# Kernel tuning notes

Measured on AMD Instinct MI355X. Metric: run time of the kernel, lower is better.

Reference implementation:

```python
import math
import jax
import jax.numpy as jnp
from jax import lax
import numpy as np

D_MODEL = 1024
BATCH = 32
SEQ = 2048
DEPTH = 2

CTX_LEN = 256
GRID_W = 64

GLA_HEADS = 6
GLA_DK = 32
GLA_DV = 64
GLA_GATE_RANK = 16
GLA_TAU = 16.0
GLA_CHUNK = 64
NAT_HEADS = 4
NAT_DH = 64
NAT_WIN_R = 8
NAT_WIN_C = 16
RW_HEADS = 6
RW_DH = 64
RW_DECAY_RANK = 64
RW_A_RANK = 64
RW_GATE_RANK = 128
RW_GN_EPS = 64e-5
RW_DECAY_SCALE = math.exp(-0.5)

ROPE_BASE = 10000.0
LN_EPS = 1e-5

GLA_QK = GLA_HEADS * GLA_DK
GLA_V = GLA_HEADS * GLA_DV
NAT_W = NAT_HEADS * NAT_DH
RW_W = RW_HEADS * RW_DH
MIX_WIDTH = GLA_V + NAT_W + RW_W
FFN_HIDDEN = ((8 * D_MODEL + 3 * 256 - 1) // (3 * 256)) * 256

GLA_SIZES = (GLA_QK, GLA_QK, GLA_V, GLA_V, 2 * GLA_GATE_RANK)
NAT_SIZES = (NAT_W, NAT_W, NAT_W)
RW_SIZES = (RW_W, RW_W, RW_W, 2 * RW_DECAY_RANK, 2 * RW_A_RANK, RW_GATE_RANK)
GLA_COLS = 2 * GLA_QK + 2 * GLA_V + 2 * GLA_GATE_RANK
NAT_COLS = 3 * NAT_W
RW_COLS = 3 * RW_W + 2 * RW_DECAY_RANK + 2 * RW_A_RANK + RW_GATE_RANK
IN_COLS = GLA_COLS + NAT_COLS + RW_COLS


def split_cols(t, sizes):
    return jnp.split(t, [int(s) for s in np.cumsum(sizes)[:-1]], axis=-1)


def layer_norm(x, w, b):
    xf = x.astype(jnp.float32)
    mu = jnp.mean(xf, axis=-1, keepdims=True)
    var = jnp.mean(jnp.square(xf - mu), axis=-1, keepdims=True)
    return (xf - mu) * lax.rsqrt(var + LN_EPS) * w.astype(jnp.float32) + b.astype(jnp.float32)


def rms_norm(x, w):
    xf = x.astype(jnp.float32)
    return xf * lax.rsqrt(jnp.mean(jnp.square(xf), axis=-1, keepdims=True) + LN_EPS) * w.astype(jnp.float32)


def group_norm_heads(x, w, b):
    xf = x.astype(jnp.float32)
    mu = jnp.mean(xf, axis=-1, keepdims=True)
    var = jnp.mean(jnp.square(xf - mu), axis=-1, keepdims=True)
    y = (xf - mu) * lax.rsqrt(var + RW_GN_EPS)
    return y * w.reshape(RW_HEADS, RW_DH).astype(jnp.float32) + b.reshape(RW_HEADS, RW_DH).astype(jnp.float32)


def ada_modulation(cvec, w_mod, b_mod):
    m = jax.nn.silu(cvec) @ w_mod + b_mod
    return jnp.split(m, 6, axis=-1)


def axial_rope_tables(n_tok, dim):
    t = jnp.arange(n_tok, dtype=jnp.int32)
    row = (t // GRID_W).astype(jnp.float32)
    col = (t % GRID_W).astype(jnp.float32)
    n_freq = dim // 4
    inv = ROPE_BASE ** (-jnp.arange(n_freq, dtype=jnp.float32) / n_freq)
    ang = jnp.concatenate([row[:, None] * inv, col[:, None] * inv], axis=-1)
    return jnp.cos(ang), jnp.sin(ang)


def apply_rope(x, cos, sin):
    xf = x.astype(jnp.float32)
    x1, x2 = xf[..., 0::2], xf[..., 1::2]
    c, s = cos[:, None, :], sin[:, None, :]
    return jnp.stack([x1 * c - x2 * s, x1 * s + x2 * c], axis=-1).reshape(x.shape)


def gla_chunked(q, k, v, logd, s0, with_out=True):
    B, H, L, DK = q.shape
    DV = v.shape[-1]
    C = GLA_CHUNK
    N = L // C
    q, k, v = (t.astype(jnp.float32).reshape(B, H, N, C, t.shape[-1]) for t in (q, k, v))
    b = jnp.cumsum(logd.astype(jnp.float32).reshape(B, H, N, C, DK), axis=3)
    b_last = b[:, :, :, -1]
    chunk_kv = jnp.einsum('bhnck,bhncv->bhnkv', k * jnp.exp(b_last[:, :, :, None] - b), v)

    def step(S, inp):
        dec, kv = inp
        return dec[..., None] * S + kv, S

    s_final, s_start = lax.scan(step, s0, (jnp.moveaxis(jnp.exp(b_last), 2, 0), jnp.moveaxis(chunk_kv, 2, 0)))
    if not with_out:
        return None, s_final
    q_e = q * jnp.exp(b)
    k_e = k * jnp.exp(-b)
    lower = jnp.tril(jnp.ones((C, C), dtype=bool))
    att = jnp.where(lower, jnp.einsum('bhnik,bhnjk->bhnij', q_e, k_e), 0.0)
    o = (jnp.einsum('bhnij,bhnjv->bhniv', att, v)
         + jnp.einsum('bhnik,bhnkv->bhniv', q_e, jnp.moveaxis(s_start, 0, 2)))
    return o.reshape(B, H, L, DV), s_final


def gla_two_way(q, k, v, logd2, s0f, s0b, with_out=True):
    of, sf = gla_chunked(q, k, v, logd2[0], s0f, with_out)
    rev = lambda t: jnp.flip(t, axis=2)
    ob, sb = gla_chunked(rev(q), rev(k), rev(v), rev(logd2[1]), s0b, with_out)
    o = of + rev(ob) if with_out else None
    return o, sf, sb


def gla_group(parts_l, parts_c, gate_up, gate_b, norm_w, rope, ctx_out):
    def prep(parts, rope_tab):
        q, k, v, g, dn = parts
        B, L, _ = q.shape
        q = q.reshape(B, L, GLA_HEADS, GLA_DK)
        k = k.reshape(B, L, GLA_HEADS, GLA_DK)
        if rope_tab is not None:
            q = apply_rope(q, *rope_tab)
            k = apply_rope(k, *rope_tab)
        z = jnp.einsum('blgr,grk->gblk', dn.reshape(B, L, 2, GLA_GATE_RANK), gate_up) + gate_b[:, None, None, :]
        logd = jax.nn.log_sigmoid(z.astype(jnp.float32)) / GLA_TAU
        logd = logd.reshape(2, B, L, GLA_HEADS, GLA_DK).transpose(0, 1, 3, 2, 4)
        bhld = lambda t: jnp.swapaxes(t, 1, 2)
        return (bhld(q) * GLA_DK ** -0.5, bhld(k), bhld(v.reshape(B, L, GLA_HEADS, GLA_DV)), logd, g)

    def readout(o, g):
        o = jnp.swapaxes(o, 1, 2)
        B, L = o.shape[:2]
        gate = jax.nn.silu(g.reshape(B, L, GLA_HEADS, GLA_DV).astype(jnp.float32))
        return (rms_norm(o, norm_w) * gate).reshape(B, L, GLA_V)

    qc, kc, vc, dc, gc = prep(parts_c, None)
    s0 = jnp.zeros((qc.shape[0], GLA_HEADS, GLA_DK, GLA_DV), jnp.float32)
    oc, sf, sb = gla_two_way(qc, kc, vc, dc, s0, s0, ctx_out)
    ql, kl, vl, dl, gl = prep(parts_l, rope)
    ol, _, _ = gla_two_way(ql, kl, vl, dl, sf, sb)
    return readout(ol, gl), (readout(oc, gc) if ctx_out else None)


def nat_group(parts_l, parts_c, rpb, ctx_out):
    ql, kl, vl = (t.reshape(t.shape[0], t.shape[1], NAT_HEADS, NAT_DH) for t in parts_l)
    qc, kc, vc = (t.reshape(t.shape[0], t.shape[1], NAT_HEADS, NAT_DH) for t in parts_c)
    B, L = ql.shape[:2]
    R = L // GRID_W
    KR = min(NAT_WIN_R, R)
    KC = NAT_WIN_C
    scale = NAT_DH ** -0.5
    r_idx = jnp.arange(R)
    rows = jnp.clip(r_idx - KR // 2, 0, R - KR)[:, None] + jnp.arange(KR)[None, :]
    cq = jnp.arange(GRID_W)
    col0 = jnp.clip(cq - KC // 2, 0, GRID_W - KC)
    in_win = (cq[None, :] >= col0[:, None]) & (cq[None, :] < col0[:, None] + KC)
    dr = rows - r_idx[:, None] + NAT_WIN_R - 1
    dc = jnp.clip(cq[None, :] - cq[:, None], -(KC - 1), KC - 1) + KC - 1
    bias = rpb[:, dr][:, :, :, dc].transpose(0, 1, 3, 2, 4)

    qg = ql.reshape(B, R, GRID_W, NAT_HEADS, NAT_DH)
    kg = kl.reshape(B, R, GRID_W, NAT_HEADS, NAT_DH)[:, rows]
    vg = vl.reshape(B, R, GRID_W, NAT_HEADS, NAT_DH)[:, rows]
    s_loc = jnp.einsum('brqhd,brkwhd->bhrqkw', qg, kg).astype(jnp.float32) * scale + bias
    s_loc = jnp.where(in_win[:, None, :], s_loc, -jnp.inf)
    s_ctx = jnp.einsum('brqhd,bchd->bhrqc', qg, kc).astype(jnp.float32) * scale
    n_loc = KR * GRID_W
    s = jnp.concatenate([s_loc.reshape(B, NAT_HEADS, R, GRID_W, n_loc), s_ctx], axis=-1)
    p = jax.nn.softmax(s, axis=-1)
    p_loc = p[..., :n_loc].reshape(B, NAT_HEADS, R, GRID_W, KR, GRID_W)
    o = (jnp.einsum('bhrqkw,brkwhd->brqhd', p_loc, vg.astype(jnp.float32))
         + jnp.einsum('bhrqc,bchd->brqhd', p[..., n_loc:], vc.astype(jnp.float32)))
    out_l = o.reshape(B, L, NAT_W)
    if not ctx_out:
        return out_l, None
    sc = jnp.einsum('bihd,bjhd->bhij', qc, kc).astype(jnp.float32) * scale
    oc = jnp.einsum('bhij,bjhd->bihd', jax.nn.softmax(sc, axis=-1), vc.astype(jnp.float32))
    return out_l, oc.reshape(B, qc.shape[1], NAT_W)


def centred_shift(y, mu):
    pad = jnp.pad(y, ((0, 0), (1, 1), (0, 0)))
    return y + (0.5 * (pad[:, :-2] + pad[:, 2:]) - y) * mu


def rwkv7_scan(r, w, k, v, kk, a, s0):
    def step(S, inp):
        r_t, w_t, k_t, v_t, kk_t, a_t = inp
        sa = jnp.einsum('bhvk,bhk->bhv', S, -kk_t)
        S = (S * w_t[:, :, None, :] + sa[..., None] * (kk_t * a_t)[:, :, None, :]
             + v_t[..., None] * k_t[:, :, None, :])
        return S, jnp.einsum('bhvk,bhk->bhv', S, r_t)

    s_final, o = lax.scan(step, s0, tuple(jnp.moveaxis(t, 1, 0) for t in (r, w, k, v, kk, a)))
    return jnp.moveaxis(o, 0, 1), s_final


def rwkv_group(P_l, P_c, mu, w0, wd2, a0, wa2, wg2, k_k, k_a, r_k, gn_w, gn_b, ctx_out):
    def heads(t):
        return t.reshape(t.shape[:-1] + (RW_HEADS, RW_DH)).astype(jnp.float32)

    def prep(P):
        y = centred_shift(P, mu)
        r, k, v, dd, ad, gd = split_cols(y, RW_SIZES)
        B, L, _ = r.shape
        d = w0[:, None, None] + jnp.einsum('blgr,grc->gblc', jnp.tanh(dd.reshape(B, L, 2, RW_DECAY_RANK)), wd2)
        w = jnp.exp(-RW_DECAY_SCALE * jax.nn.sigmoid(d.astype(jnp.float32)))
        a = jax.nn.sigmoid((a0[:, None, None] + jnp.einsum('blgr,grc->gblc', ad.reshape(B, L, 2, RW_A_RANK), wa2)).astype(jnp.float32))
        g = jax.nn.sigmoid(gd) @ wg2
        kk = heads(k * k_k)
        kk = kk * lax.rsqrt(jnp.sum(kk * kk, axis=-1, keepdims=True) + 1e-12)
        kmod = k[None].astype(jnp.float32) * (1.0 + (a - 1.0) * k_a)
        return heads(r), heads(w), heads(kmod), heads(v), kk, heads(a), g

    def two_way(st, s0f, s0b):
        r, w, k, v, kk, a, _ = st
        of, sf = rwkv7_scan(r, w[0], k[0], v, kk, a[0], s0f)
        rev = lambda t: jnp.flip(t, axis=1)
        ob, sb = rwkv7_scan(rev(r), rev(w[1]), rev(k[1]), rev(v), rev(kk), rev(a[1]), s0b)
        return of + rev(ob), sf, sb

    def readout(o, st):
        r, _, k, v, _, _, g = st
        B, L = o.shape[:2]
# ... rest of the reference not shown
```

## Files before the change

kernel.hip:

```cpp
#include <hip/hip_runtime.h>
#include <hip/hip_cooperative_groups.h>
#include <cstdio>
#include <cstdint>
namespace cg = cooperative_groups;
namespace pg8 {
#define PG8_LAS __attribute__((address_space(3)))
typedef unsigned short bf16_t;
typedef short bf16x8 __attribute__((ext_vector_type(8)));
typedef float f32x4 __attribute__((ext_vector_type(4)));
typedef unsigned u32x4 __attribute__((ext_vector_type(4)));
constexpr int BM = 256, BK = 64, HALF = 128, HTB = HALF * BK * 2  , STAGE_BYTES = 8 * HTB, NXCD = 8, WGM = 8;

__host__ __device__ __forceinline__ int lds_byte(int r, int c) { const int st = (r >> 4) * 2 + (c >> 5), rr = r & 15, cc = c & 31, ob = rr * 64 + cc * 2; return st * 1024 + (ob ^ (((ob >> 9) & 1) << 5)); }
__host__ __device__ __forceinline__ void stage_rc(int b, int& R, int& C) { const int st = b / 1024, sb = b % 1024, swz = sb ^ (((sb >> 9) & 1) << 5); R = (st >> 1) * 16 + swz / 64; C = (st & 1) * 32 + (swz % 64) / 2; }
__host__ __device__ __forceinline__ int perm32(int rho) { const int n = rho >> 4, i = rho & 15; return 8 * (i >> 2) + 4 * n + (i & 3); }

struct Unit { int pm, pn; };
struct Gemm { const bf16_t* A; const bf16_t* Bt; int M, N, K; };

struct StaticOrder {
    int nM, nN, nwg, G, c;
    __host__ __device__ void init(int M, int N, int G_, int c_) { nM = M / BM; nN = N / BM; nwg = nM * nN; G = G_; c = c_; }
    __host__ __device__ bool next(int i, Unit& u) const {
        const long L = (long)i * G + c; if (L >= nwg) return false;
// ... 234 lines not shown
#define MIXMASK 3
#endif
#ifndef ROLEMASK
#define ROLEMASK 15
#endif
#ifndef PHMASK
#define PHMASK 0xffff
#endif
constexpr int NTHR = 512, NWAVE = 8, LDS_BYTES = 147456;
constexpr int D = 1024, NB = 32, SL = 2048, CL = 256, ML = NB * SL, MC = NB * CL, MT = ML + MC;
constexpr int INC = 3488, PLD = 3584, FH = 2816, LOLD = 1920;
constexpr int C_GQ = 0, C_GK = 192, C_GV = 384, C_GG = 768, C_GDN = 1152;
constexpr int C_NQ = 1184, C_NK = 1440, C_NV = 1696;
constexpr int C_RW = 1952;
constexpr size_t OFF_WIN = 0, OFF_WOUT = 7340032, OFF_W13 = 9437184, OFF_W2 = 20971520, OFF_BT2 = 26738688, WLB = 28311552;
constexpr size_t WS_MOD = 2 * WLB, WS_ROPE = WS_MOD + 1622016, WS_BON = WS_ROPE + 262144, WS_VT = WS_BON + 3538944, WS_AY = WS_VT + 37748736,
                 WS_PB = WS_AY + 150994944, WS_LO = WS_PB + 528482304, WS_END = WS_LO + 283115520;

struct Params { const float* in[29]; float* out; unsigned char* ws; };
enum { I_X = 0, I_C, I_CTX, I_CCTX, I_WMOD, I_BMOD, I_WIN, I_GUP, I_GB, I_GNW, I_RPB, I_MU, I_W0, I_WD2, I_A0, I_WA2, I_WG2, I_KK, I_KA, I_RK, I_GNWT, I_GNB,
       I_WOUT, I_LN1W, I_LN1B, I_W13, I_W2, I_LN2W, I_LN2B };

DI const float* pin(const Params& p, int i) { asm volatile("" : "+s"(i)); return p.in[i]; }
DI float bf2f(bf16_t h) { return __uint_as_float(((unsigned)h) << 16); }
DI float bflo(unsigned u) { return __uint_as_float(u << 16); }
DI float bfhi(unsigned u) { return __uint_as_float(u & 0xffff0000u); }
DI bf16_t f2bf(float f) { return (bf16_t)(cvtpk(f, 0.f) & 0xffffu); }
DI float shx(float v, int m, int lane) { return __int_as_float(__builtin_amdgcn_ds_bpermute((lane ^ m) << 2, __float_as_int(v))); }
DI float wave_sum(float v, int lane) {
#pragma unroll
    for (int o = 1; o < 64; o <<= 1) v += shx(v, o, lane);
    return v;
}
DI void load8(const bf16_t* p, float* o) { const u32x4 u = *(const u32x4*)p; o[0] = bflo(u.x); o[1] = bfhi(u.x); o[2] = bflo(u.y); o[3] = bfhi(u.y); o[4] = bflo(u.z); o[5] = bfhi(u.z); o[6] = bflo(u.w); o[7] = bfhi(u.w); }
DI void load16(const bf16_t* p, float (&o)[16]) { load8(p, &o[0]); load8(p + 8, &o[8]); }
DI void shift16(const bf16_t* prow, bool hasm, bool hasp, const float* mu, float (&y)[16]) {
    float c0[16], cm[16], cp[16];
    load16(prow, c0);
    if (hasm) load16(prow - PLD, cm); else {
#pragma unroll
        for (int j = 0; j < 16; ++j) cm[j] = 0.f; }
    if (hasp) load16(prow + PLD, cp); else {
#pragma unroll
        for (int j = 0; j < 16; ++j) cp[j] = 0.f; }
#pragma unroll
    for (int j = 0; j < 16; ++j) y[j] = c0[j] + (0.5f * (cm[j] + cp[j]) - c0[j]) * mu[j];
}
DI void step_row(int s, int g, int b, int& row, int& ts, int& Ls) {
    if (s < CL) { ts = g ? (CL - 1 - s) : s; row = ML + b * CL + ts; Ls = CL; }
    else { const int u = s - CL; ts = g ? (SL - 1 - u) : u; row = b * SL + ts; Ls = SL; }
}

DI void transpose_item(const float* W, int N, bf16_t* WT, int Kd, size_t dst_row0, int k0, int n0, LAS float* scr, int lane) {
#pragma unroll 8
    for (int i = 0; i < 32; ++i) { const int kk = 2 * i + (lane >> 5); scr[kk * 33 + (lane & 31)] = W[(size_t)(k0 + kk) * N + n0 + (lane & 31)]; }
    asm volatile("s_waitcnt lgkmcnt(0)" ::: "memory");
    const int c = lane & 7;
#pragma unroll
    for (int j = 0; j < 4; ++j) { const int n = (lane >> 3) + 8 * j; const LAS float* s = scr + (8 * c) * 33 + n;
        u32x4 o; o.x = cvtpk(s[0 * 33], s[1 * 33]); o.y = cvtpk(s[2 * 33], s[3 * 33]); o.z = cvtpk(s[4 * 33], s[5 * 33]); o.w = cvtpk(s[6 * 33], s[7 * 33]);
        *(u32x4*)(WT + (dst_row0 + n) * Kd + k0 + 8 * c) = o; }
    asm volatile("s_waitcnt lgkmcnt(0)" ::: "memory");
}

DI void phase_prologue(const Params& p, LAS unsigned char* lds, int tid, int lane, int wave) {
    unsigned char* ws = p.ws;
// ... 72 lines not shown
            u32x2 o; o.x = cvtpk(v[0] * (1.f + sc[0]) + sh[0], v[1] * (1.f + sc[1]) + sh[1]); o.y = cvtpk(v[2] * (1.f + sc[2]) + sh[2], v[3] * (1.f + sc[3]) + sh[3]);
            *(u32x2*)(A + (size_t)row * D + c) = o; }
    }
}
DI void phase_ln(const Params& p, int lane, int wave, int nrows, const float* lnw, const float* lnb, const float* modl, int sh_ofs, int sc_ofs, bool write_x, bool write_A) {
    const int gw = blockIdx.x * NWAVE + wave, NGW = gridDim.x * NWAVE;
    bf16_t* A = (bf16_t*)(p.ws + WS_AY); float* tc = (float*)(p.ws + WS_VT);
    for (int row = gw; row < nrows; row += NGW) {
        const bool lat = row < ML;
        float* t = lat ? p.out + (size_t)row * D : tc + (size_t)(row - ML) * D;
        const int bi = lat ? (row >> 11) : 32;
        f32x4 v[4]; float s = 0.f;
#pragma unroll
        for (int j = 0; j < 4; ++j) { v[j] = *(const f32x4*)(t + 4 * (lane + 64 * j)); s += (v[j][0] + v[j][1]) + (v[j][2] + v[j][3]); }
        const float mean = wave_sum(s, lane) * (1.f / D); float s2 = 0.f;
#pragma unroll
        for (int j = 0; j < 4; ++j) { v[j] = v[j] - mean; s2 += (v[j][0] * v[j][0] + v[j][1] * v[j][1]) + (v[j][2] * v[j][2] + v[j][3] * v[j][3]); }
        const float rstd = rsqrtf(wave_sum(s2, lane) * (1.f / D) + 1e-5f);
        const float* md = modl + (size_t)bi * 6144;
#pragma unroll
        for (int j = 0; j < 4; ++j) { const int c = 4 * (lane + 64 * j); const f32x4 w = *(const f32x4*)(lnw + c), b = *(const f32x4*)(lnb + c);
            f32x4 y; y[0] = v[j][0] * rstd * w[0] + b[0]; y[1] = v[j][1] * rstd * w[1] + b[1]; y[2] = v[j][2] * rstd * w[2] + b[2]; y[3] = v[j][3] * rstd * w[3] + b[3];
            if (write_x && lat) *(f32x4*)(t + c) = y;
            else if (write_x) *(f32x4*)(t + c) = y;
            if (write_A) { const f32x4 sh = *(const f32x4*)(md + sh_ofs + c), sc = *(const f32x4*)(md + sc_ofs + c);
                u32x2 o; o.x = cvtpk(y[0] * (1.f + sc[0]) + sh[0], y[1] * (1.f + sc[1]) + sh[1]); o.y = cvtpk(y[2] * (1.f + sc[2]) + sh[2], y[3] * (1.f + sc[3]) + sh[3]);
                *(u32x2*)(A + (size_t)row * D + c) = o; } }
    }
}

DI void phase_prep(const Params& p, int l, LAS unsigned char* lds, int lane, int wave) {
    const int gw = blockIdx.x * NWAVE + wave, NGW = gridDim.x * NWAVE;
    const bf16_t* PB = (const bf16_t*)(p.ws + WS_PB); bf16_t* A2 = (bf16_t*)(p.ws + WS_AY); bf16_t* VT = (bf16_t*)(p.ws + WS_VT);
    const float* mu = pin(p, I_MU) + (size_t)l * 1536 + 1152;
    for (int row = gw; row < MT; row += NGW) {
        const bool lat = row < ML; const int t = lat ? (row & (SL - 1)) : ((row - ML) & (CL - 1)); const int Ls = lat ? SL : CL;
        const bf16_t* pr = PB + (size_t)row * PLD + C_RW + 1152;
#pragma unroll
        for (int i = 0; i < 6; ++i) { const int j = lane + 64 * i;
            const float c0 = bf2f(pr[j]); const float cm = t > 0 ? bf2f(pr[j - PLD]) : 0.f; const float cp = t < Ls - 1 ? bf2f(pr[j + PLD]) : 0.f;
            const float y = c0 + (0.5f * (cm + cp) - c0) * mu[j];
            float o;
            if (i < 2) o = 1.f - 2.f / (1.f + __expf(2.f * y)); else if (i < 4) o = y; else o = sigm(y);
            A2[(size_t)row * 384 + j] = f2bf(o); }
    }
    LAS bf16_t* tile = (LAS bf16_t*)(lds + wave * 8448);
    for (int it = gw; it < NB * 4 * 36; it += NGW) {
        const int tb = it % 36, h = (it / 36) & 3, b = it / 144;
        const int row0 = tb < 32 ? b * SL + tb * 64 : ML + b * CL + (tb - 32) * 64; const int tk0 = tb * 64;
        const bf16_t* src = PB + (size_t)row0 * PLD + C_NV + h * 64 + lane;
#pragma unroll 8
        for (int i = 0; i < 64; ++i) tile[i * 66 + lane] = src[(size_t)i * PLD];
        asm volatile("s_waitcnt vmcnt(0) lgkmcnt(0)" ::: "memory");
        bf16_t* dst = VT + ((size_t)(b * 4 + h) * 64) * 2304 + tk0 + lane;
#pragma unroll 8
        for (int d = 0; d < 64; ++d) dst[(size_t)d * 2304] = tile[lane * 66 + d];
        asm volatile("s_waitcnt lgkmcnt(0)" ::: "memory");
    }
}

#define MFMA16(a, b, c) __builtin_amdgcn_mfma_f32_16x16x32_bf16((a), (b), (c), 0, 0, 0)
DI u32x4 vload16(const bf16_t* p) { const volatile unsigned* q = (const volatile unsigned*)p; u32x4 r; r.x = q[0]; r.y = q[1]; r.z = q[2]; r.w = q[3]; return r; }
DI u32x2 vload8(const bf16_t* p) { const volatile unsigned* q = (const volatile unsigned*)p; u32x2 r; r.x = q[0]; r.y = q[1]; return r; }
struct NatPair { bf16x8 k[2][2]; u32x2 v[4][2]; u32x2 bias[2]; };
DI void nat_unit(const Params& p, int l, int id, bool isctx, int lane) {
    const bf16_t* PB = (const bf16_t*)(p.ws + WS_PB); const bf16_t* VT = (const bf16_t*)(p.ws + WS_VT); bf16_t* AY = (bf16_t*)(p.ws + WS_AY);
    const int l15 = lane & 15, g = lane >> 4;
    int b, h, r = 0, qt, qrow;
    if (!isctx) { qt = id & 3; r = (id >> 2) & 31; h = (id >> 7) & 3; b = id >> 9; qrow = b * SL + r * 64 + 16 * qt + l15; }
    else { qt = id & 15; h = (id >> 4) & 3; b = id >> 6; qrow = ML + b * CL + 16 * qt + l15; }
    const bf16_t* qp = PB + (size_t)qrow * PLD + C_NQ + h * 64 + 8 * g;
    const bf16x8 qf0 = *(const bf16x8*)qp, qf1 = *(const bf16x8*)(qp + 32);
    const int rs = min(max(r - 4, 0), 24);
    int ct_lo = 0, nct = 1;
    if (!isctx) { const int lo = min(max(16 * qt - 8, 0), 48), hi = min(max(16 * qt + 7, 0), 48) + 16; ct_lo = lo >> 4; nct = ((hi - 1) >> 4) - ct_lo + 1; }
    const int nloc = isctx ? 0 : 8 * nct, npairs = nloc / 2 + 8;
    const int qc = 16 * qt + l15, cs = min(max(qc - 8, 0), 48);
    float m = -1e30f, lsum = 0.f;
    f32x4 oacc[4];
#pragma unroll
    for (int dt = 0; dt < 4; ++dt) oacc[dt] = (f32x4){0.f, 0.f, 0.f, 0.f};
    const bf16_t* vt = VT + ((size_t)(b * 4 + h) * 64 + l15) * 2304 + 4 * g;
    const bf16_t* kbase = PB + (size_t)l15 * PLD + C_NK + h * 64 + 8 * g;
    const float* rp = pin(p, I_RPB) + (size_t)((l * 4 + h) * 15) * 31;
    NatPair ring[4];
    int iti = 0, ikr = 0, icj = 0;
#define NAT_ISSUE(slot) do { __builtin_amdgcn_sched_barrier(0); _Pragma("unroll") for (int e = 0; e < 2; ++e) { int tk, keyrow; f32x4 bs = (f32x4){0.f, 0.f, 0.f, 0.f}; \
        if (iti < nloc) { const int ct = ct_lo + icj; tk = (rs + ikr) * 64 + 16 * ct; keyrow = b * SL + tk; const float* rpr = rp + (rs + ikr - r + 7) * 31; \
            _Pragma("unroll") for (int rg = 0; rg < 4; ++rg) { const int kc = 16 * ct + 4 * g + rg; const bool vis = (kc >= cs) && (kc < cs + 16); const float bv = rpr[min(max(kc - qc + 15, 0), 30)]; bs[rg] = vis ? bv : -1e30f; } \
            if (++icj == nct) { icj = 0; ++ikr; } } \
        else { const int j = (iti - nloc) * 16; tk = SL + j; keyrow = ML + b * CL + j; } \
        ++iti; ring[slot].bias[e] = (u32x2){cvtpk(bs[0], bs[1]), cvtpk(bs[2], bs[3])}; \
        const bf16_t* kp = kbase + (size_t)keyrow * PLD; ring[slot].k[e][0] = *(const bf16x8*)kp; ring[slot].k[e][1] = *(const bf16x8*)(kp + 32); \
        _Pragma("unroll") for (int dt = 0; dt < 4; ++dt) ring[slot].v[dt][e] = *(const u32x2*)(vt + (size_t)(16 * dt) * 2304 + tk); } __builtin_amdgcn_sched_barrier(0); } while (0)
#pragma unroll
    for (int j = 0; j < 4; ++j) NAT_ISSUE(j);
    for (int pi0 = 0; pi0 < npairs; pi0 += 4) {
#pragma unroll
        for (int j = 0; j < 4; ++j) {
            const int pi = pi0 + j;
            f32x4 s[2];
#pragma unroll
            for (int e = 0; e < 2; ++e) {
                f32x4 a = (f32x4){0.f, 0.f, 0.f, 0.f};
                a = MFMA16(ring[j].k[e][0], qf0, a); a = MFMA16(ring[j].k[e][1], qf1, a);
                const u32x2 bb = ring[j].bias[e];
                s[e] = a * 0.125f + (f32x4){bflo(bb.x), bfhi(bb.x), bflo(bb.y), bfhi(bb.y)};
            }
            float tmax = fmaxf(fmaxf(fmaxf(s[0][0], s[0][1]), fmaxf(s[0][2], s[0][3])), fmaxf(fmaxf(s[1][0], s[1][1]), fmaxf(s[1][2], s[1][3])));
            tmax = fmaxf(tmax, shx(tmax, 16, lane)); tmax = fmaxf(tmax, shx(tmax, 32, lane));
            const float mn = fmaxf(m, tmax), corr = __expf(m - mn); m = mn;
            float pv[8]; float ps = 0.f;
#pragma unroll
            for (int i = 0; i < 8; ++i) { const float sv = s[i >> 2][i & 3]; pv[i] = sv > -1e29f ? __expf(sv - mn) : 0.f; ps += pv[i]; }
            lsum = lsum * corr + ps;
            u32x4 pk; pk.x = cvtpk(pv[0], pv[1]); pk.y = cvtpk(pv[2], pv[3]); pk.z = cvtpk(pv[4], pv[5]); pk.w = cvtpk(pv[6], pv[7]);
            const bf16x8 pf = __builtin_bit_cast(bf16x8, pk);
#pragma unroll
            for (int dt = 0; dt < 4; ++dt) {
                u32x4 vv; vv.x = ring[j].v[dt][0].x; vv.y = ring[j].v[dt][0].y; vv.z = ring[j].v[dt][1].x; vv.w = ring[j].v[dt][1].y;
                oacc[dt] = oacc[dt] * corr;
                oacc[dt] = MFMA16(__builtin_bit_cast(bf16x8, vv), pf, oacc[dt]);
            }
            if (pi + 4 < npairs) NAT_ISSUE(j);
        }
    }
#undef NAT_ISSUE
    lsum += shx(lsum, 16, lane); lsum += shx(lsum, 32, lane);
    const float inv = 1.0f / lsum;
    bf16_t* yp = AY + (size_t)qrow * D + 768 + h * 64 + 4 * g;
#pragma unroll
    for (int dt = 0; dt < 4; ++dt) { u32x2 o; o.x = cvtpk(oacc[dt][0] * inv, oacc[dt][1] * inv); o.y = cvtpk(oacc[dt][2] * inv, oacc[dt][3] * inv); *(u32x2*)(yp + 16 * dt) = o; }
}

constexpr int RW_STEP = 384, RW_BUF = 16 * RW_STEP, GL_STEP = 160, GL_BUF = 16 * GL_STEP, NCHUNK = (CL + SL) / 16;
struct RwRaw { u32x4 d[3][3][2]; u32x4 lo[4]; };
DI void rwkv_load(const Params& p, int item, int c, RwRaw& R, int lane) {
    const int g = item & 1, h = (item >> 1) % 6, b = item / 12;
    const int ti = lane >> 2, cg = lane & 3;
    int row, ts, Ls; step_row(16 * c + ti, g, b, row, ts, Ls);
    const int rm = ts > 0 ? row - 1 : row, rp = ts < Ls - 1 ? row + 1 : row;
    const bf16_t* PB = (const bf16_t*)(p.ws + WS_PB) + C_RW + h * 64 + 16 * cg;
    const bf16_t* p0 = PB + (size_t)row * PLD; const bf16_t* pm = PB + (size_t)rm * PLD; const bf16_t* pp = PB + (size_t)rp * PLD;
#pragma unroll
    for (int a = 0; a < 3; ++a)
#pragma unroll
        for (int hf = 0; hf < 2; ++hf) { R.d[a][0][hf] = *(const u32x4*)(pm + a * 384 + 8 * hf); R.d[a][1][hf] = *(const u32x4*)(p0 + a * 384 + 8 * hf); R.d[a][2][hf] = *(const u32x4*)(pp + a * 384 + 8 * hf); }
    const bf16_t* lo = (const bf16_t*)(p.ws + WS_LO) + (size_t)row * LOLD + (g * 6 + h) * 128 + 16 * cg;
    R.lo[0] = *(const u32x4*)lo; R.lo[1] = *(const u32x4*)(lo + 8); R.lo[2] = *(const u32x4*)(lo + 64); R.lo[3] = *(const u32x4*)(lo + 72);
}
DI void cvt8(const u32x4 u, float* o) { o[0] = bflo(u.x); o[1] = bfhi(u.x); o[2] = bflo(u.y); o[3] = bfhi(u.y); o[4] = bflo(u.z); o[5] = bfhi(u.z); o[6] = bflo(u.w); o[7] = bfhi(u.w); }
DI void rwkv_compute(const Params& p, int item, int c, const RwRaw& R, LAS float* buf, const LAS float* CST, int lane) {
    const int g = item & 1, h = (item >> 1) % 6, b = item / 12;
    const int ti = lane >> 2, cg = lane & 3;
    int row, ts, Ls; step_row(16 * c + ti, g, b, row, ts, Ls);
    const float mm = ts > 0 ? 0.5f : 0.f, mp = ts < Ls - 1 ? 0.5f : 0.f;
    float y[3][16];
#pragma unroll
    for (int a = 0; a < 3; ++a) {
        float c0[16], cm[16], cp[16];
        cvt8(R.d[a][0][0], &cm[0]); cvt8(R.d[a][0][1], &cm[8]); cvt8(R.d[a][1][0], &c0[0]); cvt8(R.d[a][1][1], &c0[8]); cvt8(R.d[a][2][0], &cp[0]); cvt8(R.d[a][2][1], &cp[8]);
#pragma unroll
        for (int j4 = 0; j4 < 4; ++j4) { const f32x4 mu = *(const LAS f32x4*)(CST + a * 64 + 16 * cg + 4 * j4);
#pragma unroll
            for (int jj = 0; jj < 4; ++jj) { const int j = 4 * j4 + jj; y[a][j] = c0[j] + ((mm * cm[j] + mp * cp[j]) - c0[j]) * mu[jj]; } }
    }
    float lw[16], a[16];
    cvt8(R.lo[0], &lw[0]); cvt8(R.lo[1], &lw[8]); cvt8(R.lo[2], &a[0]); cvt8(R.lo[3], &a[8]);
    float kkv[16]; float ss = 0.f;
#pragma unroll
    for (int j4 = 0; j4 < 4; ++j4) { const f32x4 kc = *(const LAS f32x4*)(CST + 3 * 64 + 16 * cg + 4 * j4);
#pragma unroll
        for (int jj = 0; jj < 4; ++jj) { const int j = 4 * j4 + jj; kkv[j] = y[1][j] * kc[jj]; ss += kkv[j] * kkv[j]; } }
    ss += shx(ss, 1, lane); ss += shx(ss, 2, lane);
    const float inv = rsqrtf(ss + 1e-12f);
    float bon = 0.f;
    LAS float* o = buf + ti * RW_STEP + 16 * cg;
#pragma unroll
    for (int j4 = 0; j4 < 4; ++j4) {
        const f32x4 kac = *(const LAS f32x4*)(CST + 4 * 64 + 16 * cg + 4 * j4), rkc = *(const LAS f32x4*)(CST + 5 * 64 + 16 * cg + 4 * j4);
        f32x4 w4, b4, km4, r4, kk4, v4;
#pragma unroll
        for (int jj = 0; jj < 4; ++jj) { const int j = 4 * j4 + jj;
            const float kkn = kkv[j] * inv, aj = a[j];
// ... 188 lines not shown
        for (int i = 0; i < 16; ++i) Sg[i] = (f32x2){0.f, 0.f};
        __syncthreads();
        for (int c = 0; c < NCHUNK; ++c) { gla_scan_chunk(p, item, c, GLB + (wave * 2 + (c & 1)) * GL_BUF, Sg, lane, dry); __syncthreads(); }
    } else {
        asm volatile("" : "+v"(lane));
        const int s0 = (wave - 6) * 3;
        GlRaw R0, R1, R2;
        gla_load(p, 6 * gu + s0, 0, R0, lane); gla_load(p, 6 * gu + s0 + 1, 0, R1, lane); gla_load(p, 6 * gu + s0 + 2, 0, R2, lane);
        gla_compute(p, 6 * gu + s0, 0, R0, GLB + ((s0) * 2) * GL_BUF, GUB + (s0) * 544, lane);
        gla_compute(p, 6 * gu + s0 + 1, 0, R1, GLB + ((s0 + 1) * 2) * GL_BUF, GUB + (s0 + 1) * 544, lane);
        gla_compute(p, 6 * gu + s0 + 2, 0, R2, GLB + ((s0 + 2) * 2) * GL_BUF, GUB + (s0 + 2) * 544, lane);
        gla_load(p, 6 * gu + s0, 1, R0, lane); gla_load(p, 6 * gu + s0 + 1, 1, R1, lane); gla_load(p, 6 * gu + s0 + 2, 1, R2, lane);
        __syncthreads();
        for (int c = 0; c < NCHUNK; ++c) {
            if (c + 1 < NCHUNK) { const int nb = (c + 1) & 1;
                gla_compute(p, 6 * gu + s0, c + 1, R0, GLB + ((s0) * 2 + nb) * GL_BUF, GUB + (s0) * 544, lane);
                gla_compute(p, 6 * gu + s0 + 1, c + 1, R1, GLB + ((s0 + 1) * 2 + nb) * GL_BUF, GUB + (s0 + 1) * 544, lane);
                gla_compute(p, 6 * gu + s0 + 2, c + 1, R2, GLB + ((s0 + 2) * 2 + nb) * GL_BUF, GUB + (s0 + 2) * 544, lane);
                if (c + 2 < NCHUNK) { gla_load(p, 6 * gu + s0, c + 2, R0, lane); gla_load(p, 6 * gu + s0 + 1, c + 2, R1, lane); gla_load(p, 6 * gu + s0 + 2, c + 2, R2, lane); } }
            __syncthreads(); }
    }
}
DI void phase_mixers(const Params& p, int l, LAS unsigned char* lds, int tid, int lane, int wave, bool dry = false, int which = 3) {
    const int G = gridDim.x, bx = blockIdx.x;
    if (which & 1) for (int u = bx; u < 256; u += G) { if (u < 192) scan_unit_rw(p, l, u, lds, tid, lane, wave, dry); else scan_unit_gl(p, l, u - 192, lds, tid, lane, wave, dry); }
    const int nnat = NB * 4 * 32 * 4, nnatc = l == 0 ? NB * 4 * 16 : 0;
    if (which & 2) {
        const int ntot = nnat + nnatc;
        int n1 = 0;
        if (G == 256 && NAT_GLA_PCT > 0) {
            n1 = (ntot * NAT_GLA_PCT / 100) & ~7;
            if (bx >= 192) for (int id = (bx - 192) * NWAVE + wave; id < n1; id += 64 * NWAVE) { if (id < nnat) nat_unit(p, l, id, false, lane); else nat_unit(p, l, id - nnat, true, lane); }
        }
        for (int id = n1 + bx * NWAVE + wave; id < ntot; id += G * NWAVE) { if (id < nnat) nat_unit(p, l, id, false, lane); else nat_unit(p, l, id - nnat, true, lane); }
    }
}

DI void phase_readout(const Params& p, int l, int nrows, int lane, int wave) {
    const int gw = blockIdx.x * NWAVE + wave, NGW = gridDim.x * NWAVE;
    const bf16_t* PB = (const bf16_t*)(p.ws + WS_PB); bf16_t* AY = (bf16_t*)(p.ws + WS_AY);
    const float* LOf = (const float*)(p.ws + WS_LO); const bf16_t* LOb = (const bf16_t*)(p.ws + WS_LO); const float* BON = (const float*)(p.ws + WS_BON);
    const float nw = pin(p, I_GNW)[l * 64 + lane];
    const float* gnw = pin(p, I_GNWT) + l * 384; const float* gnb = pin(p, I_GNB) + l * 384;
    const float* mu = pin(p, I_MU) + (size_t)l * 1536 + 768;
    for (int row = gw; row < nrows; row += NGW) {
        const bool lat = row < ML; const int t = lat ? (row & (SL - 1)) : ((row - ML) & (CL - 1)); const int Ls = lat ? SL : CL;
        const bf16_t* pr = PB + (size_t)row * PLD; bf16_t* yr = AY + (size_t)row * D;
        float og[6], gg[6], nat[4], orw[6], vv[6], gate[6], bon[6];
#pragma unroll
        for (int h = 0; h < 6; ++h) { og[h] = bf2f(yr[h * 64 + lane]) + bf2f(yr[384 + h * 64 + lane]); gg[h] = bf2f(pr[C_GG + h * 64 + lane]);
            orw[h] = LOf[(size_t)row * (LOLD / 2) + h * 64 + lane] + LOf[(size_t)row * (LOLD / 2) + (6 + h) * 64 + lane];
            const int cv = C_RW + 768 + h * 64 + lane; const float c0 = bf2f(pr[cv]); const float cm = t > 0 ? bf2f(pr[cv - PLD]) : 0.f; const float cp = t < Ls - 1 ? bf2f(pr[cv + PLD]) : 0.f;
            vv[h] = c0 + (0.5f * (cm + cp) - c0) * mu[h * 64 + lane];
            gate[h] = bf2f(LOb[(size_t)row * LOLD + 1536 + h * 64 + lane]);
            bon[h] = BON[(size_t)row * 12 + h] + BON[(size_t)row * 12 + 6 + h]; }
#pragma unroll
        for (int h = 0; h < 4; ++h) nat[h] = bf2f(yr[768 + h * 64 + lane]);
        float yg[6], yrw[6];
#pragma unroll
        for (int h = 0; h < 6; ++h) {
            const float ss = wave_sum(og[h] * og[h], lane);
            yg[h] = og[h] * rsqrtf(ss * (1.f / 64.f) + 1e-5f) * nw * (gg[h] * sigm(gg[h]));
            const float mean = wave_sum(orw[h], lane) * (1.f / 64.f); const float dlt = orw[h] - mean; const float var = wave_sum(dlt * dlt, lane) * (1.f / 64.f);
            const float gn = dlt * rsqrtf(var + 64e-5f) * gnw[h * 64 + lane] + gnb[h * 64 + lane];
            yrw[h] = (gn + bon[h] * vv[h]) * gate[h]; }
        asm volatile("s_waitcnt vmcnt(0)" ::: "memory");
#pragma unroll
        for (int h = 0; h < 6; ++h) { yr[h * 64 + lane] = f2bf(yg[h]); yr[640 + h * 64 + lane] = f2bf(yrw[h]); }
#pragma unroll
        for (int h = 0; h < 4; ++h) yr[384 + h * 64 + lane] = f2bf(nat[h]);
    }
}

DI void grid_sync_probe() { cg::this_grid().sync(); }
DI void run_step(const Params& p, const int step, LAS unsigned char* lds, int tid, int lane, int wave) {
    const int G = gridDim.x, bx = blockIdx.x;
    unsigned char* ws = p.ws;
    const float* MOD = (const float*)(ws + WS_MOD);
    float* TC = (float*)(ws + WS_VT);
    {
        const int l = step < 2 ? 0 : (step - 2) / 10, st = step < 2 ? -1 : (step - 2) % 10;
        unsigned char* wl = ws + (size_t)l * WLB;
        const float* modl = MOD + (size_t)l * 33 * 6144;
        const int Mff = l == 0 ? MT : ML;
        if (st == 0 || st == 2 || st == 5 || st == 7 || st == 8) {
            const bf16_t* gA = (const bf16_t*)(ws + WS_AY); const bf16_t* gB; int gM = Mff, gN = 1024, gK = 1024, mode = 2;
            bf16_t* eO = (bf16_t*)(ws + WS_PB); const float* ex = (const float*)p.out; const float* exc = (const float*)TC; int gofs = 2 * 1024;
            if (st == 0) { gB = (const bf16_t*)(wl + OFF_WIN); gM = MT; gN = PLD; mode = 0; }
            else if (st == 2) { gB = (const bf16_t*)(wl + OFF_BT2); gM = MT; gN = 2048; gK = 384; mode = 1; eO = (bf16_t*)(ws + WS_LO); }
            else if (st == 5) { gB = (const bf16_t*)(wl + OFF_WOUT); if (l == 0) { ex = pin(p, I_X); exc = pin(p, I_CTX); } }
            else if (st == 7) { gB = (const bf16_t*)(wl + OFF_W13); gN = 2 * FH; mode = 3; }
            else { gA = (const bf16_t*)(ws + WS_PB); gB = (const bf16_t*)(wl + OFF_W2); gK = FH; gofs = 5 * 1024; }
            asm volatile("" : "+s"(gK), "+s"(gM), "+s"(gN), "+s"(mode));
            const pg8::Gemm g{gA, gB, gM, gN, gK};
            const pg8::EpiAny E{mode, pg8::EpiStoreBf16{eO, PLD}, pg8::EpiLora{eO, pin(p, I_W0) + (size_t)l * 768, pin(p, I_A0) + (size_t)l * 768},
                                pg8::EpiRes{ex, exc, p.out, TC, modl, gofs}, pg8::EpiSwiglu{eO}};
            pg8::StaticOrder S; S.init(g.M, g.N, G, bx);
#if defined(PROBE_GEMM)
            int nrep = (st == 0 || st == 2 || st == 7) ? 2 : 1; asm volatile("" : "+s"(nrep));
#pragma unroll 1
            for (int rep = 0; rep < nrep; ++rep) { pg8::gemm_phase<pg8::EpiAny, pg8::StaticOrder, true, true>(lds, g, S, E, tid); __syncthreads(); }
#else
            pg8::gemm_phase<pg8::EpiAny, pg8::StaticOrder, true, true>(lds, g, S, E, tid);
#endif
        }
#ifndef ONLYGEMM
        else if (step == 0) phase_prologue(p, lds, tid, lane, wave);
        else if (step == 1) phase_modulate0(p, lane, wave);
        else if (st == 1) phase_prep(p, l, lds, lane, wave);
#if defined(PROBE_MIX)
        else if (st == 3) { int nrep = 2; asm volatile("" : "+s"(nrep));
#pragma unroll 1
            for (int rep = 0; rep < nrep; ++rep) { phase_mixers(p, l, lds, tid, lane, wave, rep + 1 < nrep, rep + 1 < nrep ? PROBE_MIX : 3); __syncthreads(); grid_sync_probe(); } }
#else
        else if (st == 3) phase_mixers(p, l, lds, tid, lane, wave);
#endif
        else if (st == 4) phase_readout(p, l, Mff, lane, wave);
        else if (st == 6) phase_ln(p, lane, wave, Mff, pin(p, I_LN1W) + l * 1024, pin(p, I_LN1B) + l * 1024, modl, 3 * 1024, 4 * 1024, true, true);
        else {
            if (l == 0) phase_ln(p, lane, wave, MT, pin(p, I_LN2W), pin(p, I_LN2B), MOD + (size_t)33 * 6144, 0, 1024, true, true);
            else phase_ln(p, lane, wave, ML, pin(p, I_LN2W) + 1024, pin(p, I_LN2B) + 1024, modl, 0, 1024, true, false);
        }
#endif
    }
}
#ifdef MULTI_LAUNCH
template <int STEP> __global__ void __launch_bounds__(NTHR, 2) k_step(Params p) {
    extern __shared__ __attribute__((aligned(16))) unsigned char smem[];
    const int tid = threadIdx.x, lane = tid & 63, wave = __builtin_amdgcn_readfirstlane(tid >> 6);
    run_step(p, STEP, (LAS unsigned char*)smem, tid, lane, wave);
}
template <int STEP> static void launch_steps(const Params& p, int grid, hipStream_t stream) {
    static bool attr_done = false;
    if (!attr_done) { (void)hipFuncSetAttribute((const void*)k_step<STEP>, hipFuncAttributeMaxDynamicSharedMemorySize, LDS_BYTES); attr_done = true; }
    hipLaunchKernelGGL(k_step<STEP>, dim3(grid), dim3(NTHR), LDS_BYTES, stream, p);
    if constexpr (STEP + 1 < 22) launch_steps<STEP + 1>(p, grid, stream);
}
#else
__global__ void __launch_bounds__(NTHR, 2) hybrid_fwd(Params p) {
    extern __shared__ __attribute__((aligned(16))) unsigned char smem[];
    LAS unsigned char* lds = (LAS unsigned char*)smem;
    cg::grid_group grid = cg::this_grid();
    const int wave0 = __builtin_amdgcn_readfirstlane((int)threadIdx.x >> 6);
#if defined(PROBE_REPEAT)
    bool repeated = false;
#endif
#pragma unroll 1
    for (int step = 0; step < 22; ++step) {
        unsigned msk = ~0u; int wave_ = wave0;
        asm volatile("" : "+s"(msk), "+s"(wave_));
        const int lane_ = (int)__builtin_amdgcn_mbcnt_hi(msk, __builtin_amdgcn_mbcnt_lo(msk, 0u));
        const int tid_ = wave_ * 64 + lane_;
        run_step(p, step, lds, tid_, lane_, wave_);
        if (step != 21) grid.sync();
#if defined(PROBE_REPEAT)
        { const int st_ = step < 2 ? -1 : (step - 2) % 10; const bool rep_ok = (PROBE_REPEAT == 1) ? (st_ == 0 || st_ == 2 || st_ == 7) : (PROBE_REPEAT == 2 ? (st_ == 1) : (step == 0));
          if (rep_ok && !repeated) { repeated = true; --step; } else repeated = false; }
#endif
    }
}
#endif

extern "C" void kernel_launch(void* const* d_in, const int* in_sizes, int n_in, void* d_out, int out_size, void* d_ws, size_t ws_size, hipStream_t stream) {
    static int grid = 0;
    if (grid == 0) {
        int dev = 0, cus = 0, per_cu = 0;
        if (n_in != 29 || ws_size < WS_END) { fprintf(stderr, "kernel_launch: unexpected n_in %d / ws_size %zu (need %zu)\n", n_in, ws_size, (size_t)WS_END); }
        hipGetDevice(&dev);
        hipDeviceGetAttribute(&cus, hipDeviceAttributeMultiprocessorCount, dev);
#ifndef MULTI_LAUNCH
        if (hipFuncSetAttribute((const void*)hybrid_fwd, hipFuncAttributeMaxDynamicSharedMemorySize, LDS_BYTES) != hipSuccess) fprintf(stderr, "kernel_launch: hipFuncSetAttribute failed\n");
        if (hipOccupancyMaxActiveBlocksPerMultiprocessor(&per_cu, (const void*)hybrid_fwd, NTHR, LDS_BYTES) != hipSuccess || per_cu < 1) { fprintf(stderr, "kernel_launch: occupancy query gave %d\n", per_cu); per_cu = 1; }
#endif
        (void)hipGetLastError();
        grid = cus > 0 ? cus : 256;
    }
    Params p{};
    for (int i = 0; i < 29; ++i) p.in[i] = (const float*)d_in[i];
    p.out = (float*)d_out; p.ws = (unsigned char*)d_ws;
#ifdef MULTI_LAUNCH
    launch_steps<0>(p, grid, stream);
#else
    void* args[] = {&p};
    hipError_t e = hipLaunchCooperativeKernel((const void*)hybrid_fwd, dim3(grid), dim3(NTHR), args, LDS_BYTES, stream);
    if (e != hipSuccess) fprintf(stderr, "kernel_launch: cooperative launch failed: %s (grid %d)\n", hipGetErrorString(e), grid);
#endif
}
```

Baseline: 10.72 ms.

## Vectorize prep and combine phases and retile V-transpose layout for NAT

The RWKV shift/activation prep and the output-combine phase move from one element per lane per head to 8 contiguous bf16 per lane with 16-byte loads and stores, and the per-head reductions become 8-lane shuffles. The V transpose now reads tiles with vector loads and writes a blocked VT layout (16-token groups), and the NAT kernel's V loads are updated to index that layout. NAT work distribution can optionally exclude blocks 192 and above, and more GEMM parameters are pinned to scalar registers. The aim is fewer memory instructions and better coalescing in bandwidth-bound phases. Lanes 48 to 63 now sit idle in the vectorized loops.

```diff
diff --git a/kernel.hip b/kernel.hip
--- a/kernel.hip
+++ b/kernel.hip
@@ -290,6 +290,7 @@
     for (int o = 1; o < 64; o <<= 1) v += shx(v, o, lane);
     return v;
 }
+DI void cvt8(const u32x4 u, float* o) { o[0] = bflo(u.x); o[1] = bfhi(u.x); o[2] = bflo(u.y); o[3] = bfhi(u.y); o[4] = bflo(u.z); o[5] = bfhi(u.z); o[6] = bflo(u.w); o[7] = bfhi(u.w); }
 DI void load8(const bf16_t* p, float* o) { const u32x4 u = *(const u32x4*)p; o[0] = bflo(u.x); o[1] = bfhi(u.x); o[2] = bflo(u.y); o[3] = bfhi(u.y); o[4] = bflo(u.z); o[5] = bfhi(u.z); o[6] = bflo(u.w); o[7] = bfhi(u.w); }
 DI void load16(const bf16_t* p, float (&o)[16]) { load8(p, &o[0]); load8(p + 8, &o[8]); }
 DI void shift16(const bf16_t* prow, bool hasm, bool hasp, const float* mu, float (&y)[16]) {
@@ -428,29 +429,40 @@
 DI void phase_prep(const Params& p, int l, LAS unsigned char* lds, int lane, int wave) {
     const int gw = blockIdx.x * NWAVE + wave, NGW = gridDim.x * NWAVE;
     const bf16_t* PB = (const bf16_t*)(p.ws + WS_PB); bf16_t* A2 = (bf16_t*)(p.ws + WS_AY); bf16_t* VT = (bf16_t*)(p.ws + WS_VT);
-    const float* mu = pin(p, I_MU) + (size_t)l * 1536 + 1152;
-    for (int row = gw; row < MT; row += NGW) {
-        const bool lat = row < ML; const int t = lat ? (row & (SL - 1)) : ((row - ML) & (CL - 1)); const int Ls = lat ? SL : CL;
-        const bf16_t* pr = PB + (size_t)row * PLD + C_RW + 1152;
-#pragma unroll
-        for (int i = 0; i < 6; ++i) { const int j = lane + 64 * i;
-            const float c0 = bf2f(pr[j]); const float cm = t > 0 ? bf2f(pr[j - PLD]) : 0.f; const float cp = t < Ls - 1 ? bf2f(pr[j + PLD]) : 0.f;
-            const float y = c0 + (0.5f * (cm + cp) - c0) * mu[j];
-            float o;
-            if (i < 2) o = 1.f - 2.f / (1.f + __expf(2.f * y)); else if (i < 4) o = y; else o = sigm(y);
-            A2[(size_t)row * 384 + j] = f2bf(o); }
-    }
-    LAS bf16_t* tile = (LAS bf16_t*)(lds + wave * 8448);
+    {
+        const int j8 = lane < 48 ? 8 * lane : 0, kind = j8 >> 7;
+        float mu[8];
+        { const float* m = pin(p, I_MU) + (size_t)l * 1536 + 1152 + j8;
+#pragma unroll
+          for (int j = 0; j < 8; ++j) mu[j] = m[j]; }
+        for (int row = gw; row < MT; row += NGW) {
+            const bool lat = row < ML; const int t = lat ? (row & (SL - 1)) : ((row - ML) & (CL - 1)); const int Ls = lat ? SL : CL;
+            const bf16_t* pr = PB + (size_t)row * PLD + C_RW + 1152 + j8;
+            const u32x4 r0 = *(const u32x4*)pr, rm = *(const u32x4*)(t > 0 ? pr - PLD : pr), rp = *(const u32x4*)(t < Ls - 1 ? pr + PLD : pr);
+            const float mm = t > 0 ? 0.5f : 0.f, mp = t < Ls - 1 ? 0.5f : 0.f;
+            float c0[8], cm[8], cp[8], o[8];
+            cvt8(r0, c0); cvt8(rm, cm); cvt8(rp, cp);
+#pragma unroll
+            for (int j = 0; j < 8; ++j) { const float y = c0[j] + ((mm * cm[j] + mp * cp[j]) - c0[j]) * mu[j];
+                o[j] = kind == 0 ? 1.f - 2.f / (1.f + __expf(2.f * y)) : (kind == 1 ? y : sigm(y)); }
+            if (lane < 48) { u32x4 w; w.x = cvtpk(o[0], o[1]); w.y = cvtpk(o[2], o[3]); w.z = cvtpk(o[4], o[5]); w.w = cvtpk(o[6], o[7]); *(u32x4*)(A2 + (size_t)row * 384 + j8) = w; }
+        }
+    }
+    LAS bf16_t* T = (LAS bf16_t*)(lds + wave * 8448);
     for (int it = gw; it < NB * 4 * 36; it += NGW) {
         const int tb = it % 36, h = (it / 36) & 3, b = it / 144;
-        const int row0 = tb < 32 ? b * SL + tb * 64 : ML + b * CL + (tb - 32) * 64; const int tk0 = tb * 64;
-        const bf16_t* src = PB + (size_t)row0 * PLD + C_NV + h * 64 + lane;
-#pragma unroll 8
-        for (int i = 0; i < 64; ++i) tile[i * 66 + lane] = src[(size_t)i * PLD];
+        const int row0 = tb < 32 ? b * SL + tb * 64 : ML + b * CL + (tb - 32) * 64;
+        const bf16_t* src = PB + (size_t)(row0 + (lane >> 3)) * PLD + C_NV + h * 64 + 8 * (lane & 7);
+#pragma unroll
+        for (int i = 0; i < 8; ++i) { const u32x4 v = *(const u32x4*)(src + (size_t)(8 * i) * PLD);
+            LAS unsigned* d = (LAS unsigned*)(T + (8 * i + (lane >> 3)) * 66 + 8 * (lane & 7)); d[0] = v.x; d[1] = v.y; d[2] = v.z; d[3] = v.w; }
         asm volatile("s_waitcnt vmcnt(0) lgkmcnt(0)" ::: "memory");
-        bf16_t* dst = VT + ((size_t)(b * 4 + h) * 64) * 2304 + tk0 + lane;
-#pragma unroll 8
-        for (int d = 0; d < 64; ++d) dst[(size_t)d * 2304] = tile[lane * 66 + d];
+        bf16_t* dst = VT + ((size_t)(b * 4 + h) * 144 + tb * 4) * 1024;
+#pragma unroll
+        for (int k = 0; k < 16; ++k) { const int u = k * 64 + lane, q = u >> 8, d = (u >> 2) & 63, kg = u & 3;
+            const LAS bf16_t* tp = T + (16 * q + 4 * kg) * 66 + d;
+            u32x2 o; o.x = (unsigned)tp[0] | ((unsigned)tp[66] << 16); o.y = (unsigned)tp[132] | ((unsigned)tp[198] << 16);
+            *(u32x2*)(dst + (size_t)(q * 64 + d) * 16 + 4 * kg) = o; }
         asm volatile("s_waitcnt lgkmcnt(0)" ::: "memory");
     }
 }
@@ -476,7 +488,7 @@
     f32x4 oacc[4];
 #pragma unroll
     for (int dt = 0; dt < 4; ++dt) oacc[dt] = (f32x4){0.f, 0.f, 0.f, 0.f};
-    const bf16_t* vt = VT + ((size_t)(b * 4 + h) * 64 + l15) * 2304 + 4 * g;
+    const bf16_t* vt = VT + (size_t)(b * 4 + h) * 144 * 1024 + l15 * 16 + 4 * g;
     const bf16_t* kbase = PB + (size_t)l15 * PLD + C_NK + h * 64 + 8 * g;
     const float* rp = pin(p, I_RPB) + (size_t)((l * 4 + h) * 15) * 31;
     NatPair ring[4];
@@ -488,7 +500,7 @@
         else { const int j = (iti - nloc) * 16; tk = SL + j; keyrow = ML + b * CL + j; } \
         ++iti; ring[slot].bias[e] = (u32x2){cvtpk(bs[0], bs[1]), cvtpk(bs[2], bs[3])}; \
         const bf16_t* kp = kbase + (size_t)keyrow * PLD; ring[slot].k[e][0] = *(const bf16x8*)kp; ring[slot].k[e][1] = *(const bf16x8*)(kp + 32); \
-        _Pragma("unroll") for (int dt = 0; dt < 4; ++dt) ring[slot].v[dt][e] = *(const u32x2*)(vt + (size_t)(16 * dt) * 2304 + tk); } __builtin_amdgcn_sched_barrier(0); } while (0)
+        _Pragma("unroll") for (int dt = 0; dt < 4; ++dt) ring[slot].v[dt][e] = *(const u32x2*)(vt + (size_t)(tk >> 4) * 1024 + dt * 256); } __builtin_amdgcn_sched_barrier(0); } while (0)
 #pragma unroll
     for (int j = 0; j < 4; ++j) NAT_ISSUE(j);
     for (int pi0 = 0; pi0 < npairs; pi0 += 4) {
@@ -545,7 +557,6 @@
     const bf16_t* lo = (const bf16_t*)(p.ws + WS_LO) + (size_t)row * LOLD + (g * 6 + h) * 128 + 16 * cg;
     R.lo[0] = *(const u32x4*)lo; R.lo[1] = *(const u32x4*)(lo + 8); R.lo[2] = *(const u32x4*)(lo + 64); R.lo[3] = *(const u32x4*)(lo + 72);
 }
-DI void cvt8(const u32x4 u, float* o) { o[0] = bflo(u.x); o[1] = bfhi(u.x); o[2] = bflo(u.y); o[3] = bfhi(u.y); o[4] = bflo(u.z); o[5] = bfhi(u.z); o[6] = bflo(u.w); o[7] = bfhi(u.w); }
 DI void rwkv_compute(const Params& p, int item, int c, const RwRaw& R, LAS float* buf, const LAS float* CST, int lane) {
     const int g = item & 1, h = (item >> 1) % 6, b = item / 12;
     const int ti = lane >> 2, cg = lane & 3;
@@ -800,7 +811,9 @@
             n1 = (ntot * NAT_GLA_PCT / 100) & ~7;
             if (bx >= 192) for (int id = (bx - 192) * NWAVE + wave; id < n1; id += 64 * NWAVE) { if (id < nnat) nat_unit(p, l, id, false, lane); else nat_unit(p, l, id - nnat, true, lane); }
         }
-        for (int id = n1 + bx * NWAVE + wave; id < ntot; id += G * NWAVE) { if (id < nnat) nat_unit(p, l, id, false, lane); else nat_unit(p, l, id - nnat, true, lane); }
+        int nwv = G * NWAVE, w0v = bx * NWAVE + wave;
+        if (G == 256 && NAT_GLA_PCT < 0) { nwv = 192 * NWAVE; if (bx >= 192) w0v = ntot; }
+        for (int id = n1 + w0v; id < ntot; id += nwv) { if (id < nnat) nat_unit(p, l, id, false, lane); else nat_unit(p, l, id - nnat, true, lane); }
     }
 }
 
@@ -808,35 +821,45 @@
     const int gw = blockIdx.x * NWAVE + wave, NGW = gridDim.x * NWAVE;
     const bf16_t* PB = (const bf16_t*)(p.ws + WS_PB); bf16_t* AY = (bf16_t*)(p.ws + WS_AY);
     const float* LOf = (const float*)(p.ws + WS_LO); const bf16_t* LOb = (const bf16_t*)(p.ws + WS_LO); const float* BON = (const float*)(p.ws + WS_BON);
-    const float nw = pin(p, I_GNW)[l * 64 + lane];
-    const float* gnw = pin(p, I_GNWT) + l * 384; const float* gnb = pin(p, I_GNB) + l * 384;
-    const float* mu = pin(p, I_MU) + (size_t)l * 1536 + 768;
+    const bool act = lane < 48; const int c8 = act ? 8 * lane : 0, h = c8 >> 6;
+    float nw[8], gnw[8], gnb[8], mu[8];
+    { const float* a = pin(p, I_GNW) + l * 64 + (c8 & 63); const float* b = pin(p, I_GNWT) + l * 384 + c8; const float* c = pin(p, I_GNB) + l * 384 + c8; const float* d = pin(p, I_MU) + (size_t)l * 1536 + 768 + c8;
+#pragma unroll
+      for (int j = 0; j < 8; ++j) { nw[j] = a[j]; gnw[j] = b[j]; gnb[j] = c[j]; mu[j] = d[j]; } }
     for (int row = gw; row < nrows; row += NGW) {
         const bool lat = row < ML; const int t = lat ? (row & (SL - 1)) : ((row - ML) & (CL - 1)); const int Ls = lat ? SL : CL;
         const bf16_t* pr = PB + (size_t)row * PLD; bf16_t* yr = AY + (size_t)row * D;
-        float og[6], gg[6], nat[4], orw[6], vv[6], gate[6], bon[6];
-#pragma unroll
-        for (int h = 0; h < 6; ++h) { og[h] = bf2f(yr[h * 64 + lane]) + bf2f(yr[384 + h * 64 + lane]); gg[h] = bf2f(pr[C_GG + h * 64 + lane]);
-            orw[h] = LOf[(size_t)row * (LOLD / 2) + h * 64 + lane] + LOf[(size_t)row * (LOLD / 2) + (6 + h) * 64 + lane];
-            const int cv = C_RW + 768 + h * 64 + lane; const float c0 = bf2f(pr[cv]); const float cm = t > 0 ? bf2f(pr[cv - PLD]) : 0.f; const float cp = t < Ls - 1 ? bf2f(pr[cv + PLD]) : 0.f;
-            vv[h] = c0 + (0.5f * (cm + cp) - c0) * mu[h * 64 + lane];
-            gate[h] = bf2f(LOb[(size_t)row * LOLD + 1536 + h * 64 + lane]);
-            bon[h] = BON[(size_t)row * 12 + h] + BON[(size_t)row * 12 + 6 + h]; }
-#pragma unroll
-        for (int h = 0; h < 4; ++h) nat[h] = bf2f(yr[768 + h * 64 + lane]);
-        float yg[6], yrw[6];
-#pragma unroll
-        for (int h = 0; h < 6; ++h) {
-            const float ss = wave_sum(og[h] * og[h], lane);
-            yg[h] = og[h] * rsqrtf(ss * (1.f / 64.f) + 1e-5f) * nw * (gg[h] * sigm(gg[h]));
-            const float mean = wave_sum(orw[h], lane) * (1.f / 64.f); const float dlt = orw[h] - mean; const float var = wave_sum(dlt * dlt, lane) * (1.f / 64.f);
-            const float gn = dlt * rsqrtf(var + 64e-5f) * gnw[h * 64 + lane] + gnb[h * 64 + lane];
-            yrw[h] = (gn + bon[h] * vv[h]) * gate[h]; }
+        const u32x4 r_of = *(const u32x4*)(yr + c8), r_ob = *(const u32x4*)(yr + 384 + c8), r_gg = *(const u32x4*)(pr + C_GG + c8);
+        const u32x4 r_nat = *(const u32x4*)(yr + 768 + 8 * (lane & 31));
+        const float* lf = LOf + (size_t)row * (LOLD / 2) + c8;
+        const f32x4 f0 = *(const f32x4*)lf, f1 = *(const f32x4*)(lf + 4), b0 = *(const f32x4*)(lf + 384), b1 = *(const f32x4*)(lf + 388);
+        const bf16_t* pv = pr + C_RW + 768 + c8;
+        const u32x4 r_v0 = *(const u32x4*)pv, r_vm = *(const u32x4*)(t > 0 ? pv - PLD : pv), r_vp = *(const u32x4*)(t < Ls - 1 ? pv + PLD : pv);
+        const u32x4 r_gt = *(const u32x4*)(LOb + (size_t)row * LOLD + 1536 + c8);
+        const float bon = BON[(size_t)row * 12 + h] + BON[(size_t)row * 12 + 6 + h];
+        const float mm = t > 0 ? 0.5f : 0.f, mp = t < Ls - 1 ? 0.5f : 0.f;
+        float of[8], ob[8], gg[8], v0[8], vm[8], vp[8], gt[8];
+        cvt8(r_of, of); cvt8(r_ob, ob); cvt8(r_gg, gg); cvt8(r_v0, v0); cvt8(r_vm, vm); cvt8(r_vp, vp); cvt8(r_gt, gt);
+        float og[8], orw[8]; float ss = 0.f, sm = 0.f;
+#pragma unroll
+        for (int j = 0; j < 8; ++j) { og[j] = of[j] + ob[j]; ss += og[j] * og[j]; orw[j] = (j < 4 ? f0[j & 3] : f1[j & 3]) + (j < 4 ? b0[j & 3] : b1[j & 3]); sm += orw[j]; }
+        ss += shx(ss, 1, lane); ss += shx(ss, 2, lane); ss += shx(ss, 4, lane);
+        sm += shx(sm, 1, lane); sm += shx(sm, 2, lane); sm += shx(sm, 4, lane);
+        const float mean = sm * (1.f / 64.f); float sq = 0.f;
+#pragma unroll
+        for (int j = 0; j < 8; ++j) { orw[j] -= mean; sq += orw[j] * orw[j]; }
+        sq += shx(sq, 1, lane); sq += shx(sq, 2, lane); sq += shx(sq, 4, lane);
+        float e1 = 1e-5f, e2 = 64e-5f; asm volatile("" : "+v"(e1), "+v"(e2));
+        const float rg = rsqrtf(ss * (1.f / 64.f) + e1), rn = rsqrtf(sq * (1.f / 64.f) + e2);
+        float yg[8], yw[8];
+#pragma unroll
+        for (int j = 0; j < 8; ++j) { yg[j] = og[j] * rg * nw[j] * (gg[j] * sigm(gg[j]));
+            const float vs = v0[j] + ((mm * vm[j] + mp * vp[j]) - v0[j]) * mu[j];
+            yw[j] = (orw[j] * rn * gnw[j] + gnb[j] + bon * vs) * gt[j]; }
         asm volatile("s_waitcnt vmcnt(0)" ::: "memory");
-#pragma unroll
-        for (int h = 0; h < 6; ++h) { yr[h * 64 + lane] = f2bf(yg[h]); yr[640 + h * 64 + lane] = f2bf(yrw[h]); }
-#pragma unroll
-        for (int h = 0; h < 4; ++h) yr[384 + h * 64 + lane] = f2bf(nat[h]);
+        if (act) { u32x4 o; o.x = cvtpk(yg[0], yg[1]); o.y = cvtpk(yg[2], yg[3]); o.z = cvtpk(yg[4], yg[5]); o.w = cvtpk(yg[6], yg[7]); *(u32x4*)(yr + c8) = o;
+            u32x4 w; w.x = cvtpk(yw[0], yw[1]); w.y = cvtpk(yw[2], yw[3]); w.z = cvtpk(yw[4], yw[5]); w.w = cvtpk(yw[6], yw[7]); *(u32x4*)(yr + 640 + c8) = w; }
+        if (lane < 32) *(u32x4*)(yr + 384 + 8 * lane) = r_nat;
     }
 }
 
@@ -859,7 +882,8 @@
             else if (st == 5) { gB = (const bf16_t*)(wl + OFF_WOUT); if (l == 0) { ex = pin(p, I_X); exc = pin(p, I_CTX); } }
             else if (st == 7) { gB = (const bf16_t*)(wl + OFF_W13); gN = 2 * FH; mode = 3; }
             else { gA = (const bf16_t*)(ws + WS_PB); gB = (const bf16_t*)(wl + OFF_W2); gK = FH; gofs = 5 * 1024; }
-            asm volatile("" : "+s"(gK), "+s"(gM), "+s"(gN), "+s"(mode));
+            asm volatile("" : "+s"(gK), "+s"(gM), "+s"(gN), "+s"(mode), "+s"(gofs));
+            asm volatile("" : "+s"(gA), "+s"(gB), "+s"(eO), "+s"(ex), "+s"(exc));
             const pg8::Gemm g{gA, gB, gM, gN, gK};
             const pg8::EpiAny E{mode, pg8::EpiStoreBf16{eO, PLD}, pg8::EpiLora{eO, pin(p, I_W0) + (size_t)l * 768, pin(p, I_A0) + (size_t)l * 768},
                                 pg8::EpiRes{ex, exc, p.out, TC, modl, gofs}, pg8::EpiSwiglu{eO}};
@@ -922,7 +946,7 @@
         run_step(p, step, lds, tid_, lane_, wave_);
         if (step != 21) grid.sync();
 #if defined(PROBE_REPEAT)
-        { const int st_ = step < 2 ? -1 : (step - 2) % 10; const bool rep_ok = (PROBE_REPEAT == 1) ? (st_ == 0 || st_ == 2 || st_ == 7) : (PROBE_REPEAT == 2 ? (st_ == 1) : (step == 0));
+        { const int st_ = step < 2 ? -1 : (step - 2) % 10; const bool rep_ok = ((PROBE_REPEAT & 1) && (st_ == 0 || st_ == 2 || st_ == 7)) || ((PROBE_REPEAT & 2) && st_ == 1) || ((PROBE_REPEAT & 4) && step == 0) || ((PROBE_REPEAT & 8) && step == 1);
           if (rep_ok && !repeated) { repeated = true; --step; } else repeated = false; }
 #endif
     }
```

Result: faster. 9.630 ms (-10.2%).
